# Kernel tuning notes

Measured on AMD Instinct MI355X. Metric: run time of the kernel, lower is better.

Reference implementation:

```python
import jax, jax.numpy as jnp
from jax import lax

D_MODEL = 1024
BATCH = 16
SEQ = 2048
DEPTH = 2
DEC_BATCH = 2
DEC_SEQ = 8192

GRID_W = 64
HEAD_DIM = 64
ATT_HEADS = 8
ATT_KV_HEADS = 2
ATT_GROUPS = ATT_HEADS // ATT_KV_HEADS
Q_BLOCK = 128
ROPE_THETA = 10000.0
GLA_HEADS = 4
GLA_DK = 64
GLA_DV = 128
GLA_GATE_RANK = 16
GLA_GATE_TAU = 16.0
GLA_CHUNK = 64
RET_HEADS = 4
RET_DK = 64
RET_DV = 128
RET_CHUNK = 128
BRANCH_W = 512
N_BRANCH = 3
D_FF = 4 * D_MODEL
EPS = 1e-6

IN_SPLITS = (ATT_HEADS * HEAD_DIM, ATT_KV_HEADS * HEAD_DIM, ATT_KV_HEADS * HEAD_DIM,
             GLA_HEADS * GLA_DK, GLA_HEADS * GLA_DK, GLA_HEADS * GLA_DV, 2 * GLA_GATE_RANK, GLA_HEADS * GLA_DV,
             RET_HEADS * RET_DK, RET_HEADS * RET_DK, RET_HEADS * RET_DV, RET_HEADS * RET_DV)
IN_WIDTH = sum(IN_SPLITS)


def rms_norm(x, g):
    xf = x.astype(jnp.float32)
    y = xf * lax.rsqrt(jnp.mean(xf * xf, axis=-1, keepdims=True) + EPS)
    return (y * g.astype(jnp.float32)).astype(x.dtype)


def head_group_norm(x):
    xf = x.astype(jnp.float32)
    mu = jnp.mean(xf, axis=-1, keepdims=True)
    xc = xf - mu
    return xc * lax.rsqrt(jnp.mean(xc * xc, axis=-1, keepdims=True) + EPS)


def split_columns(p):
    out, start = [], 0
    for w in IN_SPLITS:
        out.append(p[..., start:start + w])
        start += w
    return out


def axial_rope_tables(seq_len):
    rows = seq_len // GRID_W
    row_ids = jnp.repeat(jnp.arange(rows), GRID_W).astype(jnp.float32)
    col_ids = jnp.tile(jnp.arange(GRID_W), rows).astype(jnp.float32)
    axis_dim = HEAD_DIM // 2
    inv = ROPE_THETA ** (-jnp.arange(0, axis_dim, 2, dtype=jnp.float32) / axis_dim)
    ang_r = row_ids[:, None] * inv[None, :]
    ang_c = col_ids[:, None] * inv[None, :]
    ang_r = jnp.concatenate([ang_r, ang_r], axis=-1)
    ang_c = jnp.concatenate([ang_c, ang_c], axis=-1)
    return (jnp.cos(ang_r), jnp.sin(ang_r), jnp.cos(ang_c), jnp.sin(ang_c))


def _rotate(x, cos, sin):
    x1, x2 = jnp.split(x, 2, axis=-1)
    rot = jnp.concatenate([-x2, x1], axis=-1)
    return x * cos[:, None, :] + rot * sin[:, None, :]


def apply_axial_rope(x, rope):
    cos_r, sin_r, cos_c, sin_c = rope
    xr, xc = jnp.split(x, 2, axis=-1)
    return jnp.concatenate([_rotate(xr, cos_r, sin_r), _rotate(xc, cos_c, sin_c)], axis=-1).astype(x.dtype)


def gqa_attention(q, k, v):
    B, S = q.shape[0], q.shape[1]
    nb = S // Q_BLOCK
    qb = q.reshape(B, nb, Q_BLOCK, ATT_KV_HEADS, ATT_GROUPS, HEAD_DIM).transpose(1, 0, 2, 3, 4, 5)
    scale = HEAD_DIM ** -0.5

    def block(qi):
        s = jnp.einsum('bqhgd,bkhd->bhgqk', qi, k, preferred_element_type=jnp.float32) * scale
        p = jax.nn.softmax(s, axis=-1)
        return jnp.einsum('bhgqk,bkhd->bqhgd', p.astype(v.dtype), v)

    o = lax.map(block, qb)
    return o.transpose(1, 0, 2, 3, 4, 5).reshape(B, S, ATT_HEADS * HEAD_DIM)


def gla_scan(q, k, v, log_a):
    B, H, S, dk = q.shape
    dv = v.shape[-1]
    C = GLA_CHUNK
    n = S // C
    chunk = lambda t: t.reshape(B, H, n, C, t.shape[-1]).transpose(2, 0, 1, 3, 4)
    causal = jnp.tril(jnp.ones((C, C), dtype=bool))
    mid = C // 2 - 1

    def step(state, inp):
        qi, ki, vi, ai = inp
        qf, kf, vf = qi.astype(jnp.float32), ki.astype(jnp.float32), vi.astype(jnp.float32)
        b = jnp.cumsum(ai, axis=-2)
        b_ref = b[..., mid:mid + 1, :]
        q_in = qf * jnp.exp(b - b_ref)
        k_in = kf * jnp.exp(b_ref - b)
        s = jnp.where(causal, jnp.einsum('bhid,bhjd->bhij', q_in, k_in), 0.0)
        intra = jnp.einsum('bhij,bhjv->bhiv', s, vf)
        inter = jnp.einsum('bhid,bhdv->bhiv', qf * jnp.exp(b), state)
        b_last = b[..., -1:, :]
        new = state * jnp.exp(b_last[..., 0, :])[..., :, None] + jnp.einsum(
            'bhjd,bhjv->bhdv', kf * jnp.exp(b_last - b), vf)
        return new, intra + inter

    state0 = jnp.zeros((B, H, dk, dv), jnp.float32)
    _, o = lax.scan(step, state0, (chunk(q), chunk(k), chunk(v), chunk(log_a)))
    return o.transpose(1, 2, 0, 3, 4).reshape(B, H, S, dv)


def retention_scan(q, k, v, log_gamma):
    B, H, S, dk = q.shape
    dv = v.shape[-1]
    C = RET_CHUNK
    n = S // C
    chunk = lambda t: t.reshape(B, H, n, C, t.shape[-1]).transpose(2, 0, 1, 3, 4)
    idx = jnp.arange(C, dtype=jnp.float32)
    diff = idx[:, None] - idx[None, :]
    lg = log_gamma[:, None, None]
    decay_mask = jnp.where(diff >= 0, jnp.exp(lg * jnp.maximum(diff, 0.0)), 0.0)
    q_decay = jnp.exp(log_gamma[:, None] * (idx + 1.0))[:, :, None]
    k_decay = jnp.exp(log_gamma[:, None] * (C - 1.0 - idx))[:, :, None]
    chunk_decay = jnp.exp(log_gamma * C)[:, None, None]

    def step(state, inp):
        qi, ki, vi = inp
        qf, kf, vf = qi.astype(jnp.float32), ki.astype(jnp.float32), vi.astype(jnp.float32)
        s = jnp.einsum('bhid,bhjd->bhij', qf, kf) * decay_mask
        intra = jnp.einsum('bhij,bhjv->bhiv', s, vf)
        inter = jnp.einsum('bhid,bhdv->bhiv', qf, state) * q_decay
        new = state * chunk_decay + jnp.einsum('bhjd,bhjv->bhdv', kf * k_decay, vf)
        return new, intra + inter

    state0 = jnp.zeros((B, H, dk, dv), jnp.float32)
    _, o = lax.scan(step, state0, (chunk(q), chunk(k), chunk(v)))
    return o.transpose(1, 2, 0, 3, 4).reshape(B, H, S, dv)


def _flip(t):
    return jnp.flip(t, axis=2)


def mixer(xn, w_in, q_gain, k_gain, gla_w_gate, gla_b_gate, gla_gain, w_branch, w_merge, w_out, rope):
    B, S, D = xn.shape
    f32 = jnp.float32
    aq, ak, av, gq, gk, gv, ga, gg, rq, rk, rv, rg = split_columns(xn @ w_in)
    to_heads = lambda t, h: t.reshape(B, S, h, -1).transpose(0, 2, 1, 3)

    q = apply_axial_rope(rms_norm(aq.reshape(B, S, ATT_HEADS, HEAD_DIM), q_gain), rope)
    k = apply_axial_rope(rms_norm(ak.reshape(B, S, ATT_KV_HEADS, HEAD_DIM), k_gain), rope)
    v = av.reshape(B, S, ATT_KV_HEADS, HEAD_DIM)
    o_att = gqa_attention(q, k, v)

    gq_h = to_heads(gq, GLA_HEADS) * (GLA_DK ** -0.5)
    gk_h = to_heads(gk, GLA_HEADS)
    gv_h = to_heads(gv, GLA_HEADS)
    z = ga.astype(f32)
    la_f = jax.nn.log_sigmoid(z[..., :GLA_GATE_RANK] @ gla_w_gate[0].astype(f32)
                              + gla_b_gate[0].astype(f32)) / GLA_GATE_TAU
    la_b = jax.nn.log_sigmoid(z[..., GLA_GATE_RANK:] @ gla_w_gate[1].astype(f32)
                              + gla_b_gate[1].astype(f32)) / GLA_GATE_TAU
    la_f, la_b = to_heads(la_f, GLA_HEADS), to_heads(la_b, GLA_HEADS)
    o_g = gla_scan(gq_h, gk_h, gv_h, la_f) + _flip(
        gla_scan(_flip(gq_h), _flip(gk_h), _flip(gv_h), _flip(la_b)))
    o_g = rms_norm(o_g, gla_gain).transpose(0, 2, 1, 3).reshape(B, S, GLA_HEADS * GLA_DV)
    o_gla = (o_g * jax.nn.silu(gg.astype(f32))).astype(xn.dtype)

    rq_h = to_heads(apply_axial_rope(rq.reshape(B, S, RET_HEADS, RET_DK), rope), RET_HEADS)
    rk_h = to_heads(apply_axial_rope(rk.reshape(B, S, RET_HEADS, RET_DK), rope), RET_HEADS) * (RET_DK ** -0.5)
    rv_h = to_heads(rv, RET_HEADS)
    lg_f = jnp.log(1.0 - 2.0 ** (-5.0 - jnp.arange(RET_HEADS, dtype=f32)))
    lg_b = lg_f[::-1]
    o_r = retention_scan(rq_h, rk_h, rv_h, lg_f) + _flip(
        retention_scan(_flip(rq_h), _flip(rk_h), _flip(rv_h), lg_b))
    o_r = head_group_norm(o_r).transpose(0, 2, 1, 3).reshape(B, S, RET_HEADS * RET_DV)
    o_ret = (o_r * jax.nn.silu(rg.astype(f32))).astype(xn.dtype)

    gates = jax.nn.sigmoid((xn @ w_merge).astype(f32)).reshape(B, S, N_BRANCH, D)
    branches = (o_att, o_gla, o_ret)
    merged = gates[:, :, 0] * (branches[0] @ w_branch[0]).astype(f32)
    for i in range(1, N_BRANCH):
        merged = merged + gates[:, :, i] * (branches[i] @ w_branch[i]).astype(f32)
    return merged.astype(xn.dtype) @ w_out


def squared_relu_mlp(x, w_up, w_down):
    h = jax.nn.relu(x @ w_up)
    return (h * h) @ w_down


def trunk(x, norm_mix, norm_mlp, w_in, attn_q_norm, attn_k_norm, gla_w_gate, gla_b_gate,
          gla_out_norm, w_branch, w_merge, w_out, w_up, w_down, norm_final):
    rope = axial_rope_tables(x.shape[1])
    for l in range(DEPTH):
        h = x + mixer(rms_norm(x, norm_mix[l]), w_in[l], attn_q_norm[l], attn_k_norm[l],
                      gla_w_gate[l], gla_b_gate[l], gla_out_norm[l], w_branch[l], w_merge[l], w_out[l], rope)
        x = h + squared_relu_mlp(rms_norm(h, norm_mlp[l]), w_up[l], w_down[l])
    return rms_norm(x, norm_final)


def setup_inputs(seed: int = 0) -> dict:
    key = jax.random.key(seed)
    ks = jax.random.split(key, 20)
    f32 = jnp.float32
    nrm = lambda k, shape, scale: jax.random.normal(k, shape, f32) * scale
    gain = lambda k, shape: 1.0 + 0.02 * jax.random.normal(k, shape, f32)
    return {
        "x_prompt": jax.random.normal(ks[0], (BATCH, SEQ, D_MODEL), f32),
        "x_sample": jax.random.normal(ks[1], (DEC_BATCH, DEC_SEQ, D_MODEL), f32),
        "norm_mix": gain(ks[2], (DEPTH, D_MODEL)),
        "norm_mlp": gain(ks[3], (DEPTH, D_MODEL)),
        "w_in": nrm(ks[4], (DEPTH, D_MODEL, IN_WIDTH), D_MODEL ** -0.5),
        "attn_q_norm": gain(ks[5], (DEPTH, HEAD_DIM)),
        "attn_k_norm": gain(ks[6], (DEPTH, HEAD_DIM)),
        "gla_w_gate": nrm(ks[7], (DEPTH, 2, GLA_GATE_RANK, GLA_HEADS * GLA_DK), GLA_GATE_RANK ** -0.5),
        "gla_b_gate": nrm(ks[8], (DEPTH, 2, GLA_HEADS * GLA_DK), 0.1),
        "gla_out_norm": gain(ks[9], (DEPTH, GLA_DV)),
        "w_branch": nrm(ks[10], (DEPTH, N_BRANCH, BRANCH_W, D_MODEL), BRANCH_W ** -0.5),
        "w_merge": nrm(ks[11], (DEPTH, D_MODEL, N_BRANCH * D_MODEL), D_MODEL ** -0.5),
        "w_out": nrm(ks[12], (DEPTH, D_MODEL, D_MODEL), D_MODEL ** -0.5),
        "w_up": nrm(ks[13], (DEPTH, D_MODEL, D_FF), D_MODEL ** -0.5),
        "w_down": nrm(ks[14], (DEPTH, D_FF, D_MODEL), D_FF ** -0.5),
        "norm_final": gain(ks[15], (D_MODEL,)),
    }


def reference(x_prompt, x_sample, norm_mix, norm_mlp, w_in, attn_q_norm, attn_k_norm, gla_w_gate,
              gla_b_gate, gla_out_norm, w_branch, w_merge, w_out, w_up, w_down, norm_final):
    y_prompt = trunk(x_prompt, norm_mix, norm_mlp, w_in, attn_q_norm, attn_k_norm, gla_w_gate, gla_b_gate,
                     gla_out_norm, w_branch, w_merge, w_out, w_up, w_down, norm_final)
    y_sample = trunk(x_sample, norm_mix, norm_mlp, w_in, attn_q_norm, attn_k_norm, gla_w_gate, gla_b_gate,
                     gla_out_norm, w_branch, w_merge, w_out, w_up, w_down, norm_final)
    return (y_prompt, y_sample)
```

## Files before the change

kernel.hip:

```cpp
#include <hip/hip_runtime.h>
#include <hip/hip_cooperative_groups.h>
#include <cstdio>
#include <cstdint>
namespace cg = cooperative_groups;
namespace pg8 {
#define PG8_LAS __attribute__((address_space(3)))
typedef unsigned short bf16_t;
typedef short bf16x8 __attribute__((ext_vector_type(8)));
typedef float f32x4 __attribute__((ext_vector_type(4)));
typedef unsigned u32x4 __attribute__((ext_vector_type(4)));
constexpr int BM = 256, BK = 64, HALF = 128, HTB = HALF * BK * 2  , STAGE_BYTES = 8 * HTB, NXCD = 8, WGM = 8;

__host__ __device__ __forceinline__ int lds_byte(int r, int c) { const int st = (r >> 4) * 2 + (c >> 5), rr = r & 15, cc = c & 31, ob = rr * 64 + cc * 2; return st * 1024 + (ob ^ (((ob >> 9) & 1) << 5)); }
__host__ __device__ __forceinline__ void stage_rc(int b, int& R, int& C) { const int st = b / 1024, sb = b % 1024, swz = sb ^ (((sb >> 9) & 1) << 5); R = (st >> 1) * 16 + swz / 64; C = (st & 1) * 32 + (swz % 64) / 2; }
__host__ __device__ __forceinline__ int perm32(int rho) { const int n = rho >> 4, i = rho & 15; return 8 * (i >> 2) + 4 * n + (i & 3); }

struct Unit { int pm, pn, k0, nt; };
struct Gemm { const bf16_t* A; const bf16_t* Bt; int M, N, K; int a_grp; size_t a_grp_bytes; };

struct StaticOrder {
    int nM, nN, nwg, G, c;
    __host__ __device__ void init(int M, int N, int G_, int c_) { nM = M / BM; nN = N / BM; nwg = nM * nN; G = G_; c = c_; }
    __host__ __device__ bool next(int i, Unit& u) const {
        const long L = (long)i * G + c; if (L >= nwg) return false;
// ... 368 lines not shown
      resc=false; \
      if(__builtin_expect(__any(rm>(float)THRL),0)){ const float dl=__builtin_fmaxf(rm,0.f); mhat+=dl; \
        _Pragma("unroll") for(int r=0;r<16;++r){C0[r]-=dl;C1[r]-=dl;} \
        _Pragma("unroll") for(int r=0;r<16;++r)negm[r]=-mhat; asm volatile("":"+v"(negm)); \
        const float f=__builtin_amdgcn_exp2f(-dl); l_reg*=f; if(hi==0)wsf[r32]=f; resc=true; } } \
    SBAR(); \
    GAPB(o[0]=__builtin_amdgcn_mfma_f32_32x32x16_bf16(PAF(0),VFR(0),o[0],0,0,0), C0,0); \
    GAPB(o[1]=__builtin_amdgcn_mfma_f32_32x32x16_bf16(PAF(0),VFR(4),o[1],0,0,0), C0,4); \
    KRD(GL,0); GAPB(o[0]=__builtin_amdgcn_mfma_f32_32x32x16_bf16(PAF(1),VFR(1),o[0],0,0,0), C0,8); \
    KRD(GL,1); GAPB(o[1]=__builtin_amdgcn_mfma_f32_32x32x16_bf16(PAF(1),VFR(5),o[1],0,0,0), C0,12); \
    KRD(GL,2); GAPB(o[0]=__builtin_amdgcn_mfma_f32_32x32x16_bf16(PAF(2),VFR(2),o[0],0,0,0), C1,0); \
    KRD(GL,3); GAPB(o[1]=__builtin_amdgcn_mfma_f32_32x32x16_bf16(PAF(2),VFR(6),o[1],0,0,0), C1,4); \
    GAPB(o[0]=__builtin_amdgcn_mfma_f32_32x32x16_bf16(PAF(3),VFR(3),o[0],0,0,0), C1,8); \
    GAPB(o[1]=__builtin_amdgcn_mfma_f32_32x32x16_bf16(PAF(3),VFR(7),o[1],0,0,0), C1,12); \
    }while(0)
  int t=1;
  #undef CMASK
  #define CMASK(P0,P1,t) do{}while(0)
  for(;t+5<NT;t+=2){
    STEP(pB0,pB1,pA0,pA1,t,true,true,true);     WAIT_BAR(2); RESC(); ROT();
    STEP(pA0,pA1,pB0,pB1,t+1,true,true,true);   WAIT_BAR(2); RESC(); ROT();
  }
  #undef CMASK
  #define CMASK(P0,P1,t) do{}while(0)
  #define ENDW(tt) do{ if((tt)+3<NT){WAIT_BAR(2);} else if((tt)+2<NT){WAIT_BAR(1);} else {WAIT_BAR(0);} }while(0)
  for(;t+1<NT;t+=2){
    STEP(pB0,pB1,pA0,pA1,t,(t+3<NT),(t+1<NT),(t+1<NT));       ENDW(t);   RESC(); ROT();
    STEP(pA0,pA1,pB0,pB1,t+1,(t+4<NT),(t+2<NT),(t+2<NT));     ENDW(t+1); RESC(); ROT();
  }
  STEP(pB0,pB1,pA0,pA1,NT-1,false,false,false); RESC();
  { float sacc=pB0[0]+pB0[1]; _Pragma("unroll") for(int r=2;r<16;++r)sacc+=pB0[r]; _Pragma("unroll") for(int r=0;r<16;++r)sacc+=pB1[r]; l_reg+=sacc;
    pw0=(u32x4){PKW(pB0,0),PKW(pB0,2),PKW(pB0,4),PKW(pB0,6)};pw1=(u32x4){PKW(pB0,8),PKW(pB0,10),PKW(pB0,12),PKW(pB0,14)};pw2=(u32x4){PKW(pB1,0),PKW(pB1,2),PKW(pB1,4),PKW(pB1,6)};pw3=(u32x4){PKW(pB1,8),PKW(pB1,10),PKW(pB1,12),PKW(pB1,14)};
    SBAR(); pv(o,vb0+sl_cur,PAF(0),PAF(1),PAF(2),PAF(3)); }
  #undef PKW
  #undef PAF
  #undef VFR
  #undef PIN
  #undef MX3
  #undef GAPA
  #undef GAPB
  #undef EX
  #undef VRD
  #undef KRD
  #undef STEP
  #undef ENDW
  {auto rr=__builtin_amdgcn_permlane32_swap(__float_as_uint(l_reg),__float_as_uint(l_reg),false,false);l_reg=__uint_as_float(rr[0])+__uint_as_float(rr[1]);}
  if(hi==0)wsf[32+r32]=l_reg;asm volatile("s_waitcnt lgkmcnt(0)":::"memory");
  float rli[16];
  #pragma unroll
  for(int r=0;r<16;++r)rli[r]=__builtin_amdgcn_rcpf(wsf[32+crow(r,hi)]);
  bf16*Ow=Ou+(long)(wid*QBLK)*PO;
  { bf16*stg=(bf16*)(shm+LDS_OST)+wid*2048;
    #pragma unroll
    for(int r=0;r<16;++r){const int orow=crow(r,hi);
      #pragma unroll
      for(int d0=0;d0<2;++d0)stg[orow*64+d0*32+r32]=__float2bfloat16(o[d0][r]*rli[r]);}
    asm volatile("s_waitcnt lgkmcnt(0)":::"memory");
    #pragma unroll
    for(int i=0;i<4;++i){const int row=i*8+(lane>>3),ch=lane&7; const u32x4 v=*(const u32x4*)(stg+row*64+ch*8); ATTN_STORE16(Ow+(long)row*PO+ch*8,v);} }
  asm volatile("s_waitcnt lgkmcnt(0)\n\ts_barrier":::"memory");
  #undef DMA_K
  #undef DMA_V
  #undef CMASK
  #undef START
  #undef RESC
  #undef ROT
}
constexpr int ATTN_LDS_BYTES=LDS_BYTES;
#undef SBAR
#undef WAIT_BAR
}
#define GAS __attribute__((address_space(1)))
#define LAS __attribute__((address_space(3)))
typedef unsigned short bf16;
typedef unsigned v4u __attribute__((ext_vector_type(4)));
typedef unsigned v2u __attribute__((ext_vector_type(2)));
typedef float f32x4 __attribute__((ext_vector_type(4)));
typedef short bf16x8 __attribute__((ext_vector_type(8)));
#define LDS_WAIT() asm volatile("s_waitcnt lgkmcnt(0)" ::: "memory")
#define LDS_BARRIER() do { asm volatile("s_waitcnt lgkmcnt(0)" ::: "memory"); __builtin_amdgcn_s_barrier(); asm volatile("" ::: "memory"); } while (0)

constexpr int NWAVES = 8;
constexpr int DM = 1024, FF = 4096, DEPTH = 2;
constexpr int MH = 24576, MP = 16384;
constexpr int SP = 2048, SS = 8192;
constexpr int PW = 4096, INW = 3872;
constexpr int C_AQ = 0, C_AK = 512, C_AV = 640, C_GQ = 768, C_GK = 1024, C_GV = 1280, C_GA = 1792, C_GG = 1824, C_RQ = 2336, C_RK = 2592, C_RV = 2848, C_RG = 3360;
constexpr float EPS = 1e-6f;
constexpr float ATT_C2 = 0.125f * 1.4426950408889634f;

constexpr size_t MiB = 1u << 20;
constexpr size_t WS_CTL = 0, CTL_ZERO_BYTES = 65536;
constexpr int CW_BAR = 4096;
constexpr size_t WS_W = 1 * MiB, LW = 35 * MiB;
constexpr size_t OW_IN = 0, OW_MERGE = 8 * MiB, OW_BR = 14 * MiB, OW_OUT = 17 * MiB, OW_UP = 19 * MiB, OW_DOWN = 27 * MiB;
constexpr size_t WS_XN = 71 * MiB;
constexpr size_t WS_PROJ = 119 * MiB;
constexpr size_t WS_MERGED = WS_PROJ + 144 * MiB;
constexpr size_t WS_OBUF = 311 * MiB;
constexpr size_t OB1 = (size_t)MH * 512;
constexpr size_t WS_SCF = 431 * MiB, WS_SCD = 443 * MiB;
constexpr size_t WS_END = 444 * MiB;

constexpr int RING_BYTES = 131072, MISC_OFF = RING_BYTES + 320, LDS_BYTES = 147456;

__device__ __forceinline__ unsigned f2bf(float f) { unsigned u = __builtin_bit_cast(unsigned, f); return (u + 0x7fffu + ((u >> 16) & 1u)) >> 16; }
typedef float f32x2_t_ __attribute__((ext_vector_type(2))); typedef __bf16 bf16x2_t_ __attribute__((ext_vector_type(2)));
__device__ __forceinline__ unsigned pk2(float lo, float hi) { const f32x2_t_ v = {lo, hi}; const bf16x2_t_ b = __builtin_convertvector(v, bf16x2_t_); return __builtin_bit_cast(unsigned, b); }
__device__ __forceinline__ float bf_lo(unsigned w) { return __builtin_bit_cast(float, w << 16); }
__device__ __forceinline__ float bf_hi(unsigned w) { return __builtin_bit_cast(float, w & 0xffff0000u); }
__device__ __forceinline__ float bf1(unsigned short h) { return __builtin_bit_cast(float, (unsigned)h << 16); }
__device__ __forceinline__ void unpack8(const v4u w, float (&v)[8]) { v[0] = bf_lo(w.x); v[1] = bf_hi(w.x); v[2] = bf_lo(w.y); v[3] = bf_hi(w.y); v[4] = bf_lo(w.z); v[5] = bf_hi(w.z); v[6] = bf_lo(w.w); v[7] = bf_hi(w.w); }
__device__ __forceinline__ v4u pack8(const float (&v)[8]) { v4u w; w.x = pk2(v[0], v[1]); w.y = pk2(v[2], v[3]); w.z = pk2(v[4], v[5]); w.w = pk2(v[6], v[7]); return w; }
__device__ __forceinline__ float wave_sum(float v) {
#pragma unroll
    for (int o = 1; o < 64; o <<= 1) v += __shfl_xor(v, o);
    return v;
}
__device__ __forceinline__ float sigmoidf_fast(float a) { return __builtin_amdgcn_rcpf(1.0f + __builtin_amdgcn_exp2f(-1.4426950408889634f * a)); }

__device__ __forceinline__ void p0_transpose_item(const float* W, int K, int N, bf16* WT, int row_off, LAS float* scr, int item, int lane) {
    const int nblk = N / 32, kb = item / nblk, nb = item % nblk, k0 = 64 * kb, n0 = 32 * nb;
#pragma unroll 8
    for (int i = 0; i < 32; ++i) { const int kk = 2 * i + (lane >> 5); scr[kk * 33 + (lane & 31)] = W[(size_t)(k0 + kk) * N + n0 + (lane & 31)]; }
    LDS_WAIT(); asm volatile("" ::: "memory");
    const int c = lane & 7;
#pragma unroll
    for (int j = 0; j < 4; ++j) { const int n = (lane >> 3) + 8 * j; const LAS float* s = scr + (8 * c) * 33 + n;
        v4u o; o.x = pk2(s[0 * 33], s[1 * 33]); o.y = pk2(s[2 * 33], s[3 * 33]); o.z = pk2(s[4 * 33], s[5 * 33]); o.w = pk2(s[6 * 33], s[7 * 33]);
        *(v4u*)(WT + (size_t)(row_off + n0 + n) * K + k0 + 8 * c) = o; }
    LDS_WAIT(); asm volatile("" ::: "memory");
}

__device__ __forceinline__ void norm_rows(const float* xp, const float* xs, const float* gain, bf16* XN, int gw, int NGW, int lane_in) {
    int lane = lane_in; asm volatile("" : "+v"(lane)); asm volatile("" : "+s"(gw));
    f32x4 g[4];
#pragma unroll
    for (int j = 0; j < 4; ++j) g[j] = *((const f32x4*)gain + lane + 64 * j);
    for (int m0 = gw; m0 < MH; m0 += 4 * NGW) {
        f32x4 v[4][4]; float s[4];
#pragma unroll
        for (int r = 0; r < 4; ++r) { const int m = m0 + r * NGW; s[r] = 0.f;
            if (m < MH) { const float* xrow = m < MP ? xp + (size_t)m * DM : xs + (size_t)(m - MP) * DM; const f32x4* xr = (const f32x4*)xrow + lane;
#pragma unroll
                for (int j = 0; j < 4; ++j) v[r][j] = xr[64 * j]; } }
#pragma unroll
        for (int r = 0; r < 4; ++r) { const int m = m0 + r * NGW;
            if (m < MH) {
#pragma unroll
                for (int j = 0; j < 4; ++j) s[r] += (v[r][j].x * v[r][j].x + v[r][j].y * v[r][j].y) + (v[r][j].z * v[r][j].z + v[r][j].w * v[r][j].w);
                const float rstd = 1.0f / sqrtf(wave_sum(s[r]) * (1.f / DM) + EPS);
                unsigned long long* o8 = (unsigned long long*)(XN + (size_t)m * DM) + lane;
#pragma unroll
                for (int j = 0; j < 4; ++j) { const f32x4 y = v[r][j] * rstd * g[j]; o8[64 * j] = (unsigned long long)pk2(y.x, y.y) | ((unsigned long long)pk2(y.z, y.w) << 32); } } }
    }
}
__device__ __forceinline__ void final_norm(float* out, const float* gain, int gw, int NGW, int lane_in) {
    int lane = lane_in; asm volatile("" : "+v"(lane)); asm volatile("" : "+s"(gw));
    f32x4 g[4];
#pragma unroll
    for (int j = 0; j < 4; ++j) g[j] = *((const f32x4*)gain + lane + 64 * j);
    for (int m0 = gw; m0 < 2 * MH; m0 += 4 * NGW) {
        f32x4 v[4][4]; float s[4];
#pragma unroll
        for (int r = 0; r < 4; ++r) { const int m = m0 + r * NGW; s[r] = 0.f;
            if (m < 2 * MH) { const f32x4* xr = (const f32x4*)(out + (size_t)m * DM) + lane;
#pragma unroll
                for (int j = 0; j < 4; ++j) v[r][j] = xr[64 * j]; } }
#pragma unroll
        for (int r = 0; r < 4; ++r) { const int m = m0 + r * NGW;
            if (m < 2 * MH) { f32x4* xr = (f32x4*)(out + (size_t)m * DM) + lane;
#pragma unroll
                for (int j = 0; j < 4; ++j) s[r] += (v[r][j].x * v[r][j].x + v[r][j].y * v[r][j].y) + (v[r][j].z * v[r][j].z + v[r][j].w * v[r][j].w);
                const float rstd = 1.0f / sqrtf(wave_sum(s[r]) * (1.f / DM) + EPS);
#pragma unroll
                for (int j = 0; j < 4; ++j) xr[64 * j] = v[r][j] * rstd * g[j]; } }
    }
}

__device__ __forceinline__ void rope8(float (&v)[8], int lane, int t) {
    const int sub = lane & 7;
    const float pos = (float)((sub & 4) ? (t & 63) : (t >> 6));
    const bool upper = (sub & 2) != 0;
    const int i0 = 8 * (sub & 1);
#pragma unroll
    for (int e = 0; e < 8; ++e) {
        const float partner = __shfl_xor(v[e], 2);
        const float inv = __builtin_amdgcn_exp2f(-(float)(i0 + e) * 0.8304820237218406f);
        const float ang = pos * inv, s = __sinf(ang), c = __cosf(ang);
        v[e] = v[e] * c + (upper ? partner : -partner) * s;
    }
}
__device__ __forceinline__ float sum8lanes(float s) { s += __shfl_xor(s, 1); s += __shfl_xor(s, 2); s += __shfl_xor(s, 4); return s; }
__device__ __forceinline__ void e1_rows(bf16* proj, const float* qg, const float* kg, int gw, int NGW, int lane_in) {
    int lane = lane_in; asm volatile("" : "+v"(lane)); asm volatile("" : "+s"(gw));
    float gq[8], gk[8];
#pragma unroll
    for (int e = 0; e < 8; ++e) { gq[e] = qg[8 * (lane & 7) + e]; gk[e] = kg[8 * (lane & 7) + e]; }
    for (int m0 = gw; m0 < MH; m0 += 2 * NGW) {
        v4u wq[2], wk[2], wg2[2], wr[2];
#pragma unroll
        for (int rr = 0; rr < 2; ++rr) { const int m = (m0 + rr * NGW) < MH ? (m0 + rr * NGW) : m0; bf16* row = proj + (size_t)m * PW;
            wq[rr] = *(const v4u*)(row + C_AQ + 8 * lane); wk[rr] = *(const v4u*)(row + C_AK + 8 * (lane & 15));
            wg2[rr] = *(const v4u*)(row + C_GQ + 8 * (lane & 31)); wr[rr] = *(const v4u*)(row + (lane < 32 ? C_RQ : C_RK) + 8 * (lane & 31)); }
#pragma unroll
        for (int rr = 0; rr < 2; ++rr) { const int m = m0 + rr * NGW; if (m >= MH) break;
        const int t = m < MP ? (m & (SP - 1)) : (m - MP);
        bf16* row = proj + (size_t)m * PW;
        { float v[8]; unpack8(wq[rr], v);
          float s = 0.f;
#pragma unroll
          for (int e = 0; e < 8; ++e) s += v[e] * v[e];
          const float rstd = 1.0f / sqrtf(sum8lanes(s) * (1.f / 64.f) + EPS);
#pragma unroll
          for (int e = 0; e < 8; ++e) v[e] = v[e] * rstd * gq[e];
          rope8(v, lane, t);
#pragma unroll
          for (int e = 0; e < 8; ++e) v[e] *= ATT_C2;
          *(v4u*)(row + C_AQ + 8 * lane) = pack8(v); }
        { const int l2 = lane & 15; float v[8]; unpack8(wk[rr], v);
          float s = 0.f;
#pragma unroll
          for (int e = 0; e < 8; ++e) s += v[e] * v[e];
          const float rstd = 1.0f / sqrtf(sum8lanes(s) * (1.f / 64.f) + EPS);
#pragma unroll
          for (int e = 0; e < 8; ++e) v[e] = v[e] * rstd * gk[e];
          rope8(v, lane, t);
          if (lane < 16) *(v4u*)(row + C_AK + 8 * l2) = pack8(v); }
        { const int l2 = lane & 31;
          if (lane < 32) { float v[8]; unpack8(wg2[rr], v);
#pragma unroll
              for (int e = 0; e < 8; ++e) v[e] *= 0.125f;
              *(v4u*)(row + C_GQ + 8 * l2) = pack8(v); }
          bf16* p = row + (lane < 32 ? C_RQ : C_RK) + 8 * l2;
          float v[8]; unpack8(wr[rr], v);
          rope8(v, lane, t);
          const float sc = lane < 32 ? 1.0f : 0.125f;
#pragma unroll
          for (int e = 0; e < 8; ++e) v[e] *= sc;
          *(v4u*)p = pack8(v); }
        }
    }
}

__device__ __forceinline__ float sum16lanes(float s) { s += __shfl_xor(s, 1); s += __shfl_xor(s, 2); s += __shfl_xor(s, 4); s += __shfl_xor(s, 8); return s; }
__device__ __forceinline__ void e2_rows(const bf16* proj, bf16* obuf, const float* ggain, int gw, int NGW, int lane_in) {
    int lane = lane_in; asm volatile("" : "+v"(lane)); asm volatile("" : "+s"(gw));
    float gn[8];
#pragma unroll
    for (int e = 0; e < 8; ++e) gn[e] = ggain[8 * (lane & 15) + e];
    for (int m0 = gw; m0 < MH; m0 += 2 * NGW) {
        v4u la_[2], lb_[2], lg_[2], ra_[2], rb_[2], rg_[2];
#pragma unroll
        for (int rr = 0; rr < 2; ++rr) { const int m = (m0 + rr * NGW) < MH ? (m0 + rr * NGW) : m0; const bf16* prow = proj + (size_t)m * PW; const size_t o = (size_t)m * 512 + 8 * lane;
            la_[rr] = *(const v4u*)(obuf + 1 * OB1 + o); lb_[rr] = *(const v4u*)(obuf + 3 * OB1 + o); lg_[rr] = *(const v4u*)(prow + C_GG + 8 * lane);
            ra_[rr] = *(const v4u*)(obuf + 2 * OB1 + o); rb_[rr] = *(const v4u*)(obuf + 4 * OB1 + o); rg_[rr] = *(const v4u*)(prow + C_RG + 8 * lane); }
#pragma unroll
        for (int rr = 0; rr < 2; ++rr) { const int m = m0 + rr * NGW; if (m >= MH) break;
        const size_t o = (size_t)m * 512 + 8 * lane;
        { float a[8], b[8], g[8]; unpack8(la_[rr], a); unpack8(lb_[rr], b); unpack8(lg_[rr], g);
          float s = 0.f;
#pragma unroll
          for (int e = 0; e < 8; ++e) { a[e] += b[e]; s += a[e] * a[e]; }
          const float rstd = 1.0f / sqrtf(sum16lanes(s) * (1.f / 128.f) + EPS);
#pragma unroll
          for (int e = 0; e < 8; ++e) a[e] = a[e] * rstd * gn[e] * (g[e] * sigmoidf_fast(g[e]));
          *(v4u*)(obuf + 1 * OB1 + o) = pack8(a); }
        { float a[8], b[8], g[8]; unpack8(ra_[rr], a); unpack8(rb_[rr], b); unpack8(rg_[rr], g);
          float s = 0.f;
#pragma unroll
          for (int e = 0; e < 8; ++e) { a[e] += b[e]; s += a[e]; }
          const float mu = sum16lanes(s) * (1.f / 128.f); float q = 0.f;
#pragma unroll
          for (int e = 0; e < 8; ++e) { a[e] -= mu; q += a[e] * a[e]; }
          const float rstd = 1.0f / sqrtf(sum16lanes(q) * (1.f / 128.f) + EPS);
#pragma unroll
          for (int e = 0; e < 8; ++e) a[e] = a[e] * rstd * (g[e] * sigmoidf_fast(g[e]));
          *(v4u*)(obuf + 2 * OB1 + o) = pack8(a); }
        }
    }
}

constexpr int SC_LD = 72;
constexpr int SC_QIN = 0, SC_KIN = 9216, SC_QB = 18432, SC_KDT = 27648, SC_SM = 36864, SC_VT = 46080, SC_TOT = 64512, SC_DEC = 66560, SC_ZS = 66816, SC_END = 70912;
template <bool GLA, bool STATE_ONLY> __device__ __forceinline__ void scan_unit(LAS unsigned char* shm, const bf16* proj, bf16* outb, int row0, int len, int h, int dir,
                                                              const float* wg, const float* bg, float lgam, int c0, int c1, const float* Fprev, const float* Dprev, int nprev, float* Fout, float* Dout) {
    int tid_ = threadIdx.x; asm volatile("" : "+v"(tid_)); const int tid = tid_, lane = tid & 63, wid = __builtin_amdgcn_readfirstlane(tid >> 6), fr = lane & 15, fq = lane >> 4;
    const int cq = (GLA ? C_GQ : C_RQ) + h * 64, ck = (GLA ? C_GK : C_RK) + h * 64, cv = (GLA ? C_GV : C_RV) + h * 128, cz = C_GA + dir * 16;
    LAS bf16* qin = (LAS bf16*)(shm + SC_QIN); LAS bf16* kin = (LAS bf16*)(shm + SC_KIN); LAS bf16* qb = (LAS bf16*)(shm + SC_QB);
    LAS bf16* kdT = (LAS bf16*)(shm + SC_KDT); LAS bf16* sm = (LAS bf16*)(shm + SC_SM); LAS bf16* vT = (LAS bf16*)(shm + SC_VT);
// ... 365 lines not shown
    for (;;) {
        sum = 0u; cnt = 0u; mine = 0u;
#pragma unroll
        for (unsigned j = 0; j < 16; ++j) { const unsigned c = xb_ld(&bar[XB_XCNT(j)]); sum += c; cnt += (c > 0u) ? 1u : 0u; mine = (j == x) ? c : mine; }
        if (sum == G) break;
        __builtin_amdgcn_s_sleep(1);
        if ((++sp & 255u) == 0u) { if (xb_ld(&bar[XB_TMO])) break; if (sp > XB_SPIN_CAP) { atomicAdd(&bar[XB_TMO], 1u); break; } }
    }
    nloc = mine > 0u ? mine : 1u; nx = cnt > 0u ? cnt : 1u;
}

__device__ __forceinline__ void xcd_barrier(const XcdBarrier& b) {
    asm volatile("s_waitcnt vmcnt(0)" ::: "memory");
    __syncthreads();
    if (threadIdx.x == 0) {
        unsigned* bar = b.bar;
        __builtin_amdgcn_s_waitcnt(0);
        unsigned nloc = b.st[0], nx = b.st[1];
        if (nloc == 0u) { xcd_barrier_complete(bar, b.x, nloc, nx); b.st[0] = nloc; b.st[1] = nx; }
        const unsigned old = xb_add(&bar[XB_XSUB(b.x)], 1u);
        const unsigned gen = old / nloc;
        if (old + 1u == (gen + 1u) * nloc) {
            __builtin_amdgcn_fence(__ATOMIC_RELEASE, "agent");
            asm volatile("s_waitcnt vmcnt(0)" ::: "memory");
            const unsigned og = xb_add(&bar[XB_TOP], 1u);
            const unsigned tg = og / nx;
            if (og + 1u == (tg + 1u) * nx) xb_add(&bar[XB_TOPGEN], 1u);
            else XB_SPIN(xb_ld(&bar[XB_TOPGEN]) == tg, bar);
            __builtin_amdgcn_fence(__ATOMIC_ACQUIRE, "agent");
            xb_add(&bar[XB_XGEN(b.x)], 1u);
            asm volatile("s_waitcnt vmcnt(0)" ::: "memory");
        } else {
            XB_SPIN(xb_ld(&bar[XB_XGEN(b.x)]) == gen, bar);
            __builtin_amdgcn_fence(__ATOMIC_ACQUIRE, "agent");
            asm volatile("s_waitcnt vmcnt(0)" ::: "memory");
        }
    }
    __syncthreads();
}

struct Args { const float* in[16]; float* out; unsigned char* ws; };
__global__ void __launch_bounds__(NWAVES * 64, 2) hybrid_fwd(Args args) {
    extern __shared__ __attribute__((aligned(16))) unsigned char lds[];
    cg::grid_group grid = cg::this_grid();
    LAS unsigned char* L = (LAS unsigned char*)lds;
    volatile LAS unsigned* MISC = (volatile LAS unsigned*)(L + MISC_OFF);
    const int tid = threadIdx.x, lane = tid & 63, wave = __builtin_amdgcn_readfirstlane(tid >> 6);
    const int G = gridDim.x, bx = blockIdx.x;
    const int vcu = (G % 8 == 0) ? (bx % 8) * (G / 8) + bx / 8 : bx;
    const int gw = vcu * NWAVES + wave, NGW = G * NWAVES;
    unsigned char* ws = args.ws;
    unsigned* ctl = (unsigned*)(ws + WS_CTL);
    bf16* XN = (bf16*)(ws + WS_XN); bf16* PROJ = (bf16*)(ws + WS_PROJ); bf16* MERGED = (bf16*)(ws + WS_MERGED); bf16* OBUF = (bf16*)(ws + WS_OBUF);
    float* ACCF = (float*)(ws + WS_OBUF);
    float* SCF = (float*)(ws + WS_SCF); float* SCD = (float*)(ws + WS_SCD);
    float* out = args.out;
    for (int u = tid; u < (LDS_BYTES - RING_BYTES) / 4; u += NWAVES * 64) ((LAS unsigned*)(L + RING_BYTES))[u] = 0u;
    __syncthreads();
    XcdBarrier bar = xcd_barrier_post(ctl + CW_BAR, MISC + 8);

    {
        LAS float* scr = (LAS float*)(L + wave * 16384);
        for (int l = 0; l < DEPTH; ++l) {
            unsigned char* wl = ws + WS_W + (size_t)l * LW;
            const float* src[8] = {args.in[4] + (size_t)l * DM * INW, args.in[11] + (size_t)l * DM * 3 * DM, args.in[10] + (size_t)(l * 3 + 0) * 512 * DM, args.in[10] + (size_t)(l * 3 + 1) * 512 * DM,
                                   args.in[10] + (size_t)(l * 3 + 2) * 512 * DM, args.in[12] + (size_t)l * DM * DM, args.in[13] + (size_t)l * DM * FF, args.in[14] + (size_t)l * FF * DM};
            const int Ks[8] = {DM, DM, 512, 512, 512, DM, DM, FF}, Ns[8] = {INW, 3 * DM, DM, DM, DM, DM, FF, DM}, roff[8] = {0, 0, 0, DM, 2 * DM, 0, 0, 0};
            const size_t doff[8] = {OW_IN, OW_MERGE, OW_BR, OW_BR, OW_BR, OW_OUT, OW_UP, OW_DOWN};
#pragma unroll
            for (int mi = 0; mi < 8; ++mi) {
                const int nit = (Ks[mi] / 64) * (Ns[mi] / 32);
                for (int it = gw; it < nit; it += NGW) p0_transpose_item(src[mi], Ks[mi], Ns[mi], (bf16*)(wl + doff[mi]), roff[mi], scr, it, lane);
            }
            v4u* z = (v4u*)(wl + OW_IN + (size_t)INW * DM * 2);
            for (int i = gw * 64 + lane; i < (PW - INW) * DM * 2 / 16; i += NGW * 64) z[i] = (v4u){0u, 0u, 0u, 0u};
        }
    }
    grid.sync();

    for (int l = 0; l < DEPTH; ++l) {
        unsigned char* wl = ws + WS_W + (size_t)l * LW;
        const bf16* Win_t = (const bf16*)(wl + OW_IN); const bf16* Wmerge_t = (const bf16*)(wl + OW_MERGE); const bf16* Wbr_t = (const bf16*)(wl + OW_BR);
        const bf16* Wout_t = (const bf16*)(wl + OW_OUT); const bf16* Wup_t = (const bf16*)(wl + OW_UP); const bf16* Wdown_t = (const bf16*)(wl + OW_DOWN);
        for (int hf = 0; hf < 2; ++hf) {
            float* op = out + (size_t)hf * MP * DM; float* os = out + (size_t)(2 * MP + hf * SS) * DM;
            const float* xp = l == 0 ? args.in[0] + (size_t)hf * MP * DM : op; const float* xs = l == 0 ? args.in[1] + (size_t)hf * SS * DM : os;
            norm_rows(xp, xs, args.in[2] + l * DM, XN, gw, NGW, lane);
            xcd_barrier(bar);
            { pg8::Gemm g{XN, Win_t, MH, PW, DM, 1 << 30, 0}; pg8::StaticOrder S; S.init(MH, PW, G, bx);
              pg8::EpiBf16<0> E{PROJ, PW, 0, 0};
              pg8::gemm_phase<pg8::EpiBf16<0>, pg8::StaticOrder, true, true>(L, g, S, E); }
            xcd_barrier(bar);
            e1_rows(PROJ, args.in[5] + l * 64, args.in[6] + l * 64, gw, NGW, lane);
            xcd_barrier(bar);
            for (int pass = 0; pass < 2; ++pass) {
                unsigned* qctr = ctl + 64 * (1 + (l * 2 + hf) * 2 + pass);
                const int NU = pass == 0 ? 560 : 832;
                for (;;) {
                    if (tid == 0) MISC[0] = atomicAdd(qctr, 1u);
                    __syncthreads();
                    const int u = (int)MISC[0];
                    __syncthreads();
                    if (u >= NU) break;
                    int kind, r = 0, seg = 0, row0 = 0, len = 0, slot0 = 0, au = 0;
                    if (pass == 0) {
                        if (u < 256) { kind = 1; au = u; }
                        else if (u < 368) { kind = 0; r = (u - 256) / 7; seg = (u - 256) % 7; row0 = MP; len = SS; slot0 = r * 8; }
                        else if (u < 496) { kind = 0; const int s2 = u - 368; r = s2 & 15; seg = 0; row0 = (s2 >> 4) * SP; len = SP; slot0 = 128 + s2 * 2; }
                        else { kind = 1; au = 256 + (u - 496); }
                    } else {
                        if (u < 128) { kind = 0; r = u >> 3; seg = u & 7; row0 = MP; len = SS; slot0 = r * 8; }
                        else if (u < 384) { kind = 0; const int s2 = (u - 128) >> 1; r = s2 & 15; seg = (u - 128) & 1; row0 = (s2 >> 4) * SP; len = SP; slot0 = 128 + s2 * 2; }
                        else { kind = 1; au = 320 + (u - 384); }
                    }
#ifndef PROBE_SCAN_REPS
#define PROBE_SCAN_REPS 1
#endif
#ifndef PROBE_ATT_REPS
#define PROBE_ATT_REPS 1
#endif
                    if (kind == 0) {
                      for (int rep_ = 0; rep_ < PROBE_SCAN_REPS; ++rep_) {
                        const int mixer = r >> 3, h = (r >> 1) & 3, dir = r & 1;
                        float* Fs = SCF + (size_t)slot0 * 8192; float* Ds = SCD + (size_t)slot0 * 64;
                        const int c0 = seg * 16, c1 = c0 + 16;
                        if (mixer == 0) {
                            const float* wgp = args.in[7] + (size_t)(l * 2 + dir) * 16 * 256; const float* bgp = args.in[8] + (size_t)(l * 2 + dir) * 256; bf16* ob = OBUF + (size_t)(1 + 2 * dir) * OB1;
                            if (pass == 0) scan_unit<true, true>(L, PROJ, ob, row0, len, h, dir, wgp, bgp, 0.f, c0, c1, Fs, Ds, 0, Fs + (size_t)seg * 8192, Ds + seg * 64);
                            else scan_unit<true, false>(L, PROJ, ob, row0, len, h, dir, wgp, bgp, 0.f, c0, c1, Fs, Ds, seg, nullptr, nullptr);
                        } else {
                            const int hh = dir == 0 ? h : 3 - h; const float lg = __logf(1.0f - __builtin_amdgcn_exp2f(-5.0f - (float)hh)); bf16* ob = OBUF + (size_t)(2 + 2 * dir) * OB1;
                            if (pass == 0) scan_unit<false, true>(L, PROJ, ob, row0, len, h, dir, nullptr, nullptr, lg, c0, c1, Fs, Ds, 0, Fs + (size_t)seg * 8192, Ds + seg * 64);
                            else scan_unit<false, false>(L, PROJ, ob, row0, len, h, dir, nullptr, nullptr, lg, c0, c1, Fs, Ds, seg, nullptr, nullptr);
                        }
                      }
                    } else {
                        int nt, hk, qb, hq;
                        if (au < 256) { row0 = MP; nt = SS / 64; hk = au >> 7; qb = (au >> 2) & 31; hq = au & 3; }
                        else { const int a2 = au - 256, rr = a2 & 63; row0 = (a2 >> 6) * SP; nt = SP / 64; hk = rr >> 5; qb = (rr >> 2) & 7; hq = rr & 3; }
                        const int h = hk * 4 + hq;
                        const attn_body::bf16* P = (const attn_body::bf16*)PROJ;
                        for (int rep_ = 0; rep_ < PROBE_ATT_REPS; ++rep_)
                        attn_body::attn_unit<8>(P + (size_t)(row0 + qb * 256) * PW + C_AQ + h * 64, P + (size_t)row0 * PW + C_AK + hk * 64, P + (size_t)row0 * PW + C_AV + hk * 64,
                                                (attn_body::bf16*)OBUF + (size_t)(row0 + qb * 256) * 512 + h * 64, nt, (char*)lds);
                    }
                }
                xcd_barrier(bar);
            }
            e2_rows(PROJ, OBUF, args.in[9] + l * 128, gw, NGW, lane);
            xcd_barrier(bar);
            { pg8::Gemm g{OBUF, Wbr_t, MH, 3 * DM, 512, 4, OB1 * 2}; pg8::StaticOrder S; S.init(MH, 3 * DM, G, bx);
              pg8::EpiBf16<0> E{PROJ, DM, DM, (size_t)MH * DM};
              pg8::gemm_phase<pg8::EpiBf16<0>, pg8::StaticOrder, true, true>(L, g, S, E); }
            xcd_barrier(bar);
            { pg8::Gemm g{XN, Wmerge_t, MH, 3 * DM, DM, 1 << 30, 0}; pg8::MergeOrder S; S.init(MH, G, bx);
              pg8::EpiMerge E{PROJ, (size_t)MH * DM, ACCF, MERGED};
              pg8::gemm_phase<pg8::EpiMerge, pg8::MergeOrder, true, true>(L, g, S, E); }
            xcd_barrier(bar);
            { pg8::Gemm g{MERGED, Wout_t, MH, DM, DM, 1 << 30, 0}; pg8::StaticOrder S; S.init(MH, DM, G, bx);
              pg8::EpiRes E{xp, xs, op, os, DM / 64};
              pg8::gemm_phase<pg8::EpiRes, pg8::StaticOrder, true, true>(L, g, S, E); }
            xcd_barrier(bar);
            norm_rows(op, os, args.in[3] + l * DM, XN, gw, NGW, lane);
            xcd_barrier(bar);
            { pg8::Gemm g{XN, Wup_t, MH, FF, DM, 1 << 30, 0}; pg8::StaticOrder S; S.init(MH, FF, G, bx);
              pg8::EpiBf16<2> E{PROJ, FF, 0, 0};
              pg8::gemm_phase<pg8::EpiBf16<2>, pg8::StaticOrder, true, true>(L, g, S, E); }
            xcd_barrier(bar);
            { pg8::Gemm g{PROJ, Wdown_t, MH, DM, FF, 1 << 30, 0}; pg8::EpiRes E{op, os, op, os, FF / 64};
              pg8::StaticOrder S; S.init(MH, DM, G, bx); pg8::gemm_phase<pg8::EpiRes, pg8::StaticOrder, true, true>(L, g, S, E); }
            xcd_barrier(bar);
        }
    }
    final_norm(out, args.in[15], gw, NGW, lane);
}

extern "C" void kernel_launch(void* const* d_in, const int* in_sizes, int n_in, void* d_out, int out_size, void* d_ws, size_t ws_size, hipStream_t stream) {
    static int grid = 0;
    if (grid == 0) {
        if (n_in != 16 || out_size != 2 * MH * DM || ws_size < WS_END) { fprintf(stderr, "kernel_launch: unexpected shapes (n_in %d, out %d, ws %zu)\n", n_in, out_size, ws_size); grid = -1; return; }
        int dev = 0, cus = 0, per_cu = 0;
        if (hipGetDevice(&dev) != hipSuccess || hipDeviceGetAttribute(&cus, hipDeviceAttributeMultiprocessorCount, dev) != hipSuccess) { grid = -1; return; }
        if (hipFuncSetAttribute((const void*)hybrid_fwd, hipFuncAttributeMaxDynamicSharedMemorySize, LDS_BYTES) != hipSuccess) { fprintf(stderr, "kernel_launch: hipFuncSetAttribute failed\n"); grid = -1; return; }
        if (hipOccupancyMaxActiveBlocksPerMultiprocessor(&per_cu, (const void*)hybrid_fwd, NWAVES * 64, LDS_BYTES) != hipSuccess || per_cu < 1) { fprintf(stderr, "kernel_launch: occupancy query says %d\n", per_cu); per_cu = 1; }
        (void)hipGetLastError();
        grid = cus;
    }
    if (grid < 0) return;
    if (hipMemsetAsync((char*)d_ws + WS_CTL, 0, CTL_ZERO_BYTES, stream) != hipSuccess) { fprintf(stderr, "kernel_launch: memset failed\n"); return; }
    Args a{};
    for (int i = 0; i < 16; ++i) a.in[i] = (const float*)d_in[i];
    a.out = (float*)d_out; a.ws = (unsigned char*)d_ws;
    void* kargs[] = {&a};
    const hipError_t le = hipLaunchCooperativeKernel((const void*)hybrid_fwd, dim3(grid), dim3(NWAVES * 64), kargs, LDS_BYTES, stream);
    if (le != hipSuccess) fprintf(stderr, "kernel_launch: cooperative launch failed: %s (grid %d)\n", hipGetErrorName(le), grid);
}
```

Measured before the change: 6.732 ms.

## Split trunk into three homogeneous 16K-row slabs instead of two mixed halves

Changes the per-layer row partition from two 24576-row halves (each mixing prompt and sample rows) to three 16384-row slabs. The first two slabs hold only prompt sequences and the third holds only the two sample sequences. Each slab's scan/attention work queue is rebuilt to be homogeneous, which removes the mixed-length special cases and simplifies the index math. The cost is a third pass per layer, with extra barriers and weight re-streaming, plus smaller GEMM M per phase, which may under-fill the grid.

```diff
diff --git a/kernel.hip b/kernel.hip
--- a/kernel.hip
+++ b/kernel.hip
@@ -474,7 +474,7 @@
 
 constexpr int NWAVES = 8;
 constexpr int DM = 1024, FF = 4096, DEPTH = 2;
-constexpr int MH = 24576, MP = 16384;
+constexpr int MH = 16384, MP = MH, MTOT = 49152;
 constexpr int SP = 2048, SS = 8192;
 constexpr int PW = 4096, INW = 3872;
 constexpr int C_AQ = 0, C_AK = 512, C_AV = 640, C_GQ = 768, C_GK = 1024, C_GV = 1280, C_GA = 1792, C_GG = 1824, C_RQ = 2336, C_RK = 2592, C_RV = 2848, C_RG = 3360;
@@ -552,16 +552,16 @@
     f32x4 g[4];
 #pragma unroll
     for (int j = 0; j < 4; ++j) g[j] = *((const f32x4*)gain + lane + 64 * j);
-    for (int m0 = gw; m0 < 2 * MH; m0 += 4 * NGW) {
+    for (int m0 = gw; m0 < MTOT; m0 += 4 * NGW) {
         f32x4 v[4][4]; float s[4];
 #pragma unroll
         for (int r = 0; r < 4; ++r) { const int m = m0 + r * NGW; s[r] = 0.f;
-            if (m < 2 * MH) { const f32x4* xr = (const f32x4*)(out + (size_t)m * DM) + lane;
+            if (m < MTOT) { const f32x4* xr = (const f32x4*)(out + (size_t)m * DM) + lane;
 #pragma unroll
                 for (int j = 0; j < 4; ++j) v[r][j] = xr[64 * j]; } }
 #pragma unroll
         for (int r = 0; r < 4; ++r) { const int m = m0 + r * NGW;
-            if (m < 2 * MH) { f32x4* xr = (f32x4*)(out + (size_t)m * DM) + lane;
+            if (m < MTOT) { f32x4* xr = (f32x4*)(out + (size_t)m * DM) + lane;
 #pragma unroll
                 for (int j = 0; j < 4; ++j) s[r] += (v[r][j].x * v[r][j].x + v[r][j].y * v[r][j].y) + (v[r][j].z * v[r][j].z + v[r][j].w * v[r][j].w);
                 const float rstd = 1.0f / sqrtf(wave_sum(s[r]) * (1.f / DM) + EPS);
@@ -584,7 +584,7 @@
     }
 }
 __device__ __forceinline__ float sum8lanes(float s) { s += __shfl_xor(s, 1); s += __shfl_xor(s, 2); s += __shfl_xor(s, 4); return s; }
-__device__ __forceinline__ void e1_rows(bf16* proj, const float* qg, const float* kg, int gw, int NGW, int lane_in) {
+__device__ __forceinline__ void e1_rows(bf16* proj, const float* qg, const float* kg, int seqmask, int gw, int NGW, int lane_in) {
     int lane = lane_in; asm volatile("" : "+v"(lane)); asm volatile("" : "+s"(gw));
     float gq[8], gk[8];
 #pragma unroll
@@ -597,7 +597,7 @@
             wg2[rr] = *(const v4u*)(row + C_GQ + 8 * (lane & 31)); wr[rr] = *(const v4u*)(row + (lane < 32 ? C_RQ : C_RK) + 8 * (lane & 31)); }
 #pragma unroll
         for (int rr = 0; rr < 2; ++rr) { const int m = m0 + rr * NGW; if (m >= MH) break;
-        const int t = m < MP ? (m & (SP - 1)) : (m - MP);
+        const int t = m & seqmask;
         bf16* row = proj + (size_t)m * PW;
         { float v[8]; unpack8(wq[rr], v);
           float s = 0.f;
@@ -1129,37 +1129,37 @@
         unsigned char* wl = ws + WS_W + (size_t)l * LW;
         const bf16* Win_t = (const bf16*)(wl + OW_IN); const bf16* Wmerge_t = (const bf16*)(wl + OW_MERGE); const bf16* Wbr_t = (const bf16*)(wl + OW_BR);
         const bf16* Wout_t = (const bf16*)(wl + OW_OUT); const bf16* Wup_t = (const bf16*)(wl + OW_UP); const bf16* Wdown_t = (const bf16*)(wl + OW_DOWN);
-        for (int hf = 0; hf < 2; ++hf) {
-            float* op = out + (size_t)hf * MP * DM; float* os = out + (size_t)(2 * MP + hf * SS) * DM;
-            const float* xp = l == 0 ? args.in[0] + (size_t)hf * MP * DM : op; const float* xs = l == 0 ? args.in[1] + (size_t)hf * SS * DM : os;
+        for (int hf = 0; hf < 3; ++hf) {
+            const bool smp = hf == 2; const int seqmask = smp ? SS - 1 : SP - 1;
+            float* op = out + (size_t)hf * MH * DM; float* os = op;
+            const float* xp = l == 0 ? (smp ? args.in[1] : args.in[0] + (size_t)hf * MH * DM) : op; const float* xs = xp;
             norm_rows(xp, xs, args.in[2] + l * DM, XN, gw, NGW, lane);
             xcd_barrier(bar);
             { pg8::Gemm g{XN, Win_t, MH, PW, DM, 1 << 30, 0}; pg8::StaticOrder S; S.init(MH, PW, G, bx);
               pg8::EpiBf16<0> E{PROJ, PW, 0, 0};
               pg8::gemm_phase<pg8::EpiBf16<0>, pg8::StaticOrder, true, true>(L, g, S, E); }
             xcd_barrier(bar);
-            e1_rows(PROJ, args.in[5] + l * 64, args.in[6] + l * 64, gw, NGW, lane);
+            e1_rows(PROJ, args.in[5] + l * 64, args.in[6] + l * 64, seqmask, gw, NGW, lane);
             xcd_barrier(bar);
             for (int pass = 0; pass < 2; ++pass) {
-                unsigned* qctr = ctl + 64 * (1 + (l * 2 + hf) * 2 + pass);
-                const int NU = pass == 0 ? 560 : 832;
+                unsigned* qctr = ctl + 64 * (1 + (l * 3 + hf) * 2 + pass);
+                const int NU = smp ? (pass == 0 ? 480 : 512) : (pass == 0 ? 512 : 384);
                 for (;;) {
                     if (tid == 0) MISC[0] = atomicAdd(qctr, 1u);
                     __syncthreads();
                     const int u = (int)MISC[0];
                     __syncthreads();
                     if (u >= NU) break;
-                    int kind, r = 0, seg = 0, row0 = 0, len = 0, slot0 = 0, au = 0;
-                    if (pass == 0) {
-                        if (u < 256) { kind = 1; au = u; }
-                        else if (u < 368) { kind = 0; r = (u - 256) / 7; seg = (u - 256) % 7; row0 = MP; len = SS; slot0 = r * 8; }
-                        else if (u < 496) { kind = 0; const int s2 = u - 368; r = s2 & 15; seg = 0; row0 = (s2 >> 4) * SP; len = SP; slot0 = 128 + s2 * 2; }
-                        else { kind = 1; au = 256 + (u - 496); }
+                    int kind, key = 0, seg = 0, au = 0;
+                    if (smp) {
+                        if (pass == 0) { if (u < 256) { kind = 1; au = u; } else { kind = 0; key = (u - 256) / 7; seg = (u - 256) % 7; } }
+                        else { if (u < 256) { kind = 1; au = 256 + u; } else { kind = 0; key = (u - 256) >> 3; seg = (u - 256) & 7; } }
                     } else {
-                        if (u < 128) { kind = 0; r = u >> 3; seg = u & 7; row0 = MP; len = SS; slot0 = r * 8; }
-                        else if (u < 384) { kind = 0; const int s2 = (u - 128) >> 1; r = s2 & 15; seg = (u - 128) & 1; row0 = (s2 >> 4) * SP; len = SP; slot0 = 128 + s2 * 2; }
-                        else { kind = 1; au = 320 + (u - 384); }
+                        if (pass == 0) { if (u < 128) { kind = 0; key = u; seg = 0; } else { kind = 1; au = u - 128; } }
+                        else { if (u < 256) { kind = 0; key = u >> 1; seg = u & 1; } else { kind = 1; au = 384 + (u - 256); } }
                     }
+                    const int len = smp ? SS : SP, nseg = smp ? 8 : 2;
+                    const int r = key & 15; int row0 = (key >> 4) * len; const int slot0 = key * nseg;
 #ifndef PROBE_SCAN_REPS
 #define PROBE_SCAN_REPS 1
 #endif
@@ -1183,8 +1183,8 @@
                       }
                     } else {
                         int nt, hk, qb, hq;
-                        if (au < 256) { row0 = MP; nt = SS / 64; hk = au >> 7; qb = (au >> 2) & 31; hq = au & 3; }
-                        else { const int a2 = au - 256, rr = a2 & 63; row0 = (a2 >> 6) * SP; nt = SP / 64; hk = rr >> 5; qb = (rr >> 2) & 7; hq = rr & 3; }
+                        if (smp) { const int rr = au & 255; row0 = (au >> 8) * SS; nt = SS / 64; hk = rr >> 7; qb = (rr >> 2) & 31; hq = rr & 3; }
+                        else { const int rr = au & 63; row0 = (au >> 6) * SP; nt = SP / 64; hk = rr >> 5; qb = (rr >> 2) & 7; hq = rr & 3; }
                         const int h = hk * 4 + hq;
                         const attn_body::bf16* P = (const attn_body::bf16*)PROJ;
                         for (int rep_ = 0; rep_ < PROBE_ATT_REPS; ++rep_)
@@ -1225,7 +1225,7 @@
 extern "C" void kernel_launch(void* const* d_in, const int* in_sizes, int n_in, void* d_out, int out_size, void* d_ws, size_t ws_size, hipStream_t stream) {
     static int grid = 0;
     if (grid == 0) {
-        if (n_in != 16 || out_size != 2 * MH * DM || ws_size < WS_END) { fprintf(stderr, "kernel_launch: unexpected shapes (n_in %d, out %d, ws %zu)\n", n_in, out_size, ws_size); grid = -1; return; }
+        if (n_in != 16 || out_size != MTOT * DM || ws_size < WS_END) { fprintf(stderr, "kernel_launch: unexpected shapes (n_in %d, out %d, ws %zu)\n", n_in, out_size, ws_size); grid = -1; return; }
         int dev = 0, cus = 0, per_cu = 0;
         if (hipGetDevice(&dev) != hipSuccess || hipDeviceGetAttribute(&cus, hipDeviceAttributeMultiprocessorCount, dev) != hipSuccess) { grid = -1; return; }
         if (hipFuncSetAttribute((const void*)hybrid_fwd, hipFuncAttributeMaxDynamicSharedMemorySize, LDS_BYTES) != hipSuccess) { fprintf(stderr, "kernel_launch: hipFuncSetAttribute failed\n"); grid = -1; return; }
```

After: 6.511 ms. 3.3% less time.
